# Optimization experiments

Hardware: AMD Instinct MI355X
Metric: run time of the kernel (lower is better)

The kernel has to match this reference:

```python
import math
import jax, jax.numpy as jnp
from jax import lax

D_MODEL = 1024
BATCH = 32
SEQ = 256
DEPTH = 2
DEC_BATCH = 8
DEC_SEQ = 2048
PAST_LEN = 256

GRID_W = 64
N_HEADS = 8
KV_HEADS = 2
HEAD_DIM = 64
Q_PER_KV = N_HEADS // KV_HEADS
ATTN_W = N_HEADS * HEAD_DIM
KV_W = KV_HEADS * HEAD_DIM
CONV_W = D_MODEL // 4
HYENA_W = D_MODEL // 4
MIX_W = ATTN_W + CONV_W + HYENA_W
IN_W = ATTN_W + 2 * KV_W + 2 * CONV_W + 3 * HYENA_W
WINDOW = 128
BLOCK = 128
CONV_K = 31
SHORT_K = 3
HYENA_ORDER = 2
HYENA_EMB = 33
HYENA_BANDS = (HYENA_EMB - 1) // 2
HYENA_HID = 64
D_FF = 2816
N_MOD = 9
ROPE_BASE = 10000.0
EPS = 1e-6
NEG_INF = -1e30


F32 = jnp.float32


def rmsnorm(x, g):
    xf = x.astype(F32)
    y = xf * lax.rsqrt(jnp.mean(xf * xf, axis=-1, keepdims=True) + EPS)
    return (y * g.astype(F32)).astype(x.dtype)


def layernorm(x, g, b):
    xf = x.astype(F32)
    mu = jnp.mean(xf, axis=-1, keepdims=True)
    var = jnp.mean(jnp.square(xf - mu), axis=-1, keepdims=True)
    y = (xf - mu) * lax.rsqrt(var + EPS)
    return (y * g.astype(F32) + b.astype(F32)).astype(x.dtype)


def swiglu(h, wg, wu, wd):
    return (jax.nn.silu(h @ wg) * (h @ wu)) @ wd


def depthwise_conv(x, w, b):
    k = w.shape[0]
    y = lax.conv_general_dilated(x, w[:, None, :].astype(x.dtype), (1,), ((k // 2, k // 2),),
                                 dimension_numbers=('NWC', 'WIO', 'NWC'),
                                 feature_group_count=x.shape[-1])
    return y + b


def rope_2d(x):
    L = x.shape[1]
    rows = L // GRID_W
    row = jnp.repeat(jnp.arange(rows), GRID_W)
    col = jnp.arange(rows * GRID_W) % GRID_W
    nf = HEAD_DIM // 4
    inv = ROPE_BASE ** (-jnp.arange(nf, dtype=F32) / nf)
    xf = x.astype(F32)

    def rot(xp, pos):
        ang = pos.astype(F32)[:, None] * inv[None, :]
        cos = jnp.cos(ang)[None, :, None, :]
        sin = jnp.sin(ang)[None, :, None, :]
        a, b = xp[..., :nf], xp[..., nf:]
        return jnp.concatenate([a * cos - b * sin, b * cos + a * sin], axis=-1)

    half = HEAD_DIM // 2
    out = jnp.concatenate([rot(xf[..., :half], row), rot(xf[..., half:], col)], axis=-1)
    return out.astype(x.dtype)


def context_attention(q, k, v, sink):
    B, L = q.shape[0], q.shape[1]
    nb = L // BLOCK
    qb = q.reshape(B, nb, BLOCK, KV_HEADS, Q_PER_KV, HEAD_DIM).swapaxes(0, 1)
    sk = jnp.broadcast_to(sink.astype(F32).reshape(1, KV_HEADS, Q_PER_KV, 1, 1),
                          (B, KV_HEADS, Q_PER_KV, BLOCK, 1))
    scale = HEAD_DIM ** -0.5

    def one(qblk):
        s = jnp.einsum('bqgrd,bkgd->bgrqk', qblk, k).astype(F32) * scale
        p = jax.nn.softmax(jnp.concatenate([s, sk], axis=-1), axis=-1)[..., :-1]
        return jnp.einsum('bgrqk,bkgd->bqgrd', p.astype(v.dtype), v)

    o = lax.map(one, qb)
    return o.swapaxes(0, 1).reshape(B, L, ATTN_W)


def latent_attention(q, k, v, kc, vc, sink):
    B, L = q.shape[0], q.shape[1]
    nb = L // BLOCK
    nloc = 3 * BLOCK
    qb = q.reshape(B, nb, BLOCK, KV_HEADS, Q_PER_KV, HEAD_DIM).swapaxes(0, 1)
    pad = ((0, 0), (BLOCK, BLOCK), (0, 0), (0, 0))
    kp = jnp.pad(k, pad)
    vp = jnp.pad(v, pad)
    qi = jnp.arange(BLOCK)
    kj = jnp.arange(nloc)
    band = jnp.abs(kj[None, :] - BLOCK - qi[:, None]) <= WINDOW
    sk = jnp.broadcast_to(sink.astype(F32).reshape(1, KV_HEADS, Q_PER_KV, 1, 1),
                          (B, KV_HEADS, Q_PER_KV, BLOCK, 1))
    scale = HEAD_DIM ** -0.5

    def one(args):
        qblk, b = args
        kw = lax.dynamic_slice_in_dim(kp, b * BLOCK, nloc, axis=1)
        vw = lax.dynamic_slice_in_dim(vp, b * BLOCK, nloc, axis=1)
        j = (b - 1) * BLOCK + kj
        valid = band & ((j >= 0) & (j < L))[None, :]
        s_loc = jnp.einsum('bqgrd,bkgd->bgrqk', qblk, kw).astype(F32) * scale
        s_loc = jnp.where(valid, s_loc, NEG_INF)
        s_ctx = jnp.einsum('bqgrd,bcgd->bgrqc', qblk, kc).astype(F32) * scale
        p = jax.nn.softmax(jnp.concatenate([s_loc, s_ctx, sk], axis=-1), axis=-1)
        o = jnp.einsum('bgrqk,bkgd->bqgrd', p[..., :nloc].astype(v.dtype), vw)
        o = o + jnp.einsum('bgrqc,bcgd->bqgrd', p[..., nloc:-1].astype(vc.dtype), vc)
        return o

    o = lax.map(one, (qb, jnp.arange(nb)))
    return o.swapaxes(0, 1).reshape(B, L, ATTN_W)


def conformer_conv(u, dw, dwb, lng, lnb, pw):
    a, g = jnp.split(u, 2, axis=-1)
    y = a * jax.nn.sigmoid(g)
    y = depthwise_conv(y, dw, dwb)
    y = jax.nn.silu(layernorm(y, lng, lnb))
    return y @ pw


def hyena_filters(L, w1, b1, f1, w2, b2, f2, w3, log_decay):
    t = jnp.arange(L, dtype=F32)
    tn = t / (L - 1)
    bands = jnp.linspace(1e-4, HYENA_BANDS - 1, HYENA_BANDS, dtype=F32)
    ang = 2.0 * math.pi * t[:, None] * bands[None, :] / L
    z = jnp.concatenate([tn[:, None], jnp.cos(ang), -jnp.sin(ang)], axis=-1)
    h = jnp.sin(f1.astype(F32) * (z @ w1.astype(F32) + b1.astype(F32)))
    h = jnp.sin(f2.astype(F32) * (h @ w2.astype(F32) + b2.astype(F32)))
    h = (h @ w3.astype(F32)).reshape(L, HYENA_ORDER, 2, HYENA_W)
    decay = jnp.exp(log_decay.astype(F32)).reshape(HYENA_ORDER, 2, HYENA_W)
    h = h * jnp.exp(-tn[:, None, None, None] * decay[None])
    h = h * lax.rsqrt(jnp.sum(h * h, axis=(0, 2), keepdims=True) + EPS)
    return h


def bidir_longconv(u, hf, hb):
    L, C = u.shape[1], u.shape[2]
    hc = jnp.concatenate([hf, jnp.zeros((1, C), F32), hb[1:][::-1]], axis=0)
    U = jnp.fft.rfft(u.astype(F32), n=2 * L, axis=1)
    H = jnp.fft.rfft(hc, axis=0)
    y = jnp.fft.irfft(U * H[None], n=2 * L, axis=1)[:, :L]
    return y.astype(u.dtype)


def hyena_mixer(u, sw, sb, w1, b1, f1, w2, b2, f2, w3, log_decay, bias):
    L = u.shape[1]
    u = depthwise_conv(u, sw, sb)
    vv, x1, x2 = jnp.split(u, 3, axis=-1)
    h = hyena_filters(L, w1, b1, f1, w2, b2, f2, w3, log_decay)
    y = x1 * (bidir_longconv(vv, h[:, 0, 0], h[:, 0, 1]) + bias[0] * vv)
    y = x2 * (bidir_longconv(y, h[:, 1, 0], h[:, 1, 1]) + bias[1] * y)
    return y


def token_mix(h, l, P, cache):
    B, L = h.shape[0], h.shape[1]
    z = h @ P['w_in'][l]
    o1 = ATTN_W
    o2 = o1 + KV_W
    o3 = o2 + KV_W
    o4 = o3 + 2 * CONV_W
    q = z[..., :o1].reshape(B, L, N_HEADS, HEAD_DIM)
    k = z[..., o1:o2].reshape(B, L, KV_HEADS, HEAD_DIM)
    v = z[..., o2:o3].reshape(B, L, KV_HEADS, HEAD_DIM)
    if cache is None:
        att = context_attention(q, k, v, P['attn_sink'][l])
        kv_out = (k, v)
    else:
        att = latent_attention(rope_2d(q), rope_2d(k), v, cache[0], cache[1], P['attn_sink'][l])
        kv_out = None
    conv = conformer_conv(z[..., o3:o4], P['conv_dw'][l], P['conv_dw_b'][l],
                          P['conv_ln_g'][l], P['conv_ln_b'][l], P['conv_pw'][l])
    hy = hyena_mixer(z[..., o4:], P['hy_short_w'][l], P['hy_short_b'][l],
                     P['hy_w1'][l], P['hy_b1'][l], P['hy_f1'][l],
                     P['hy_w2'][l], P['hy_b2'][l], P['hy_f2'][l],
                     P['hy_w3'][l], P['hy_log_decay'][l], P['hy_bias'][l])
    out = jnp.concatenate([att, conv, hy], axis=-1) @ P['w_out'][l]
    return out, kv_out


def trunk_layer(x, cond, l, P, cache):
    mod = (jax.nn.silu(cond) @ P['w_mod'][l] + P['b_mod'][l])[:, None, :]
    sh1, sc1, g1, sh2, sc2, g2, sh3, sc3, g3 = jnp.split(mod, N_MOD, axis=-1)
    h = rmsnorm(x, P['g_ffn1'][l]) * (1 + sc1) + sh1
    x = x + 0.5 * g1 * swiglu(h, P['w1_gate'][l], P['w1_up'][l], P['w1_down'][l])
    h = rmsnorm(x, P['g_mix'][l]) * (1 + sc2) + sh2
    m, kv = token_mix(h, l, P, cache)
    x = x + g2 * m
    h = rmsnorm(x, P['g_ffn2'][l]) * (1 + sc3) + sh3
    x = x + 0.5 * g3 * swiglu(h, P['w2_gate'][l], P['w2_up'][l], P['w2_down'][l])
    return x, kv


def setup_inputs(seed: int = 0) -> dict:
    key = jax.random.key(seed)
    keys = iter(jax.random.split(key, 48))

    def nrm(shape, std):
        return std * jax.random.normal(next(keys), shape, F32)

    def gain(shape):
        return 1.0 + nrm(shape, 0.05)

    D = D_MODEL
    cache_shape = (DEC_BATCH, DEPTH, PAST_LEN, KV_HEADS, HEAD_DIM)
    return {
        'x_prompt': nrm((BATCH, SEQ, D), 1.0),
        'x_sample': nrm((DEC_BATCH, DEC_SEQ, D), 1.0),
        'c': nrm((DEC_BATCH, D), 1.0),
        'cache_k': nrm(cache_shape, 1.0),
        'cache_v': nrm(cache_shape, 1.0),
        'c_ctx': nrm((D,), 1.0),
        'w_mod': nrm((DEPTH, D, N_MOD * D), 0.5 * D ** -0.5),
        'b_mod': nrm((DEPTH, N_MOD * D), 0.02),
        'g_ffn1': gain((DEPTH, D)),
        'g_mix': gain((DEPTH, D)),
        'g_ffn2': gain((DEPTH, D)),
        'g_final': gain((D,)),
        'w1_gate': nrm((DEPTH, D, D_FF), D ** -0.5),
        'w1_up': nrm((DEPTH, D, D_FF), D ** -0.5),
        'w1_down': nrm((DEPTH, D_FF, D), D_FF ** -0.5),
        'w2_gate': nrm((DEPTH, D, D_FF), D ** -0.5),
        'w2_up': nrm((DEPTH, D, D_FF), D ** -0.5),
        'w2_down': nrm((DEPTH, D_FF, D), D_FF ** -0.5),
        'w_in': nrm((DEPTH, D, IN_W), D ** -0.5),
        'w_out': nrm((DEPTH, MIX_W, D), MIX_W ** -0.5),
# ... rest of the reference not shown
```

## Files before the change

### kernel.hip

```cpp
#include <hip/hip_runtime.h>
#include <hip/hip_cooperative_groups.h>
#include <cstdio>
#include <cstdint>
namespace cg = cooperative_groups;

#ifndef MK_SINGLE
#define MK_SINGLE 1
#endif

constexpr int D = 1024, DFF = 2816, INW = 2048;
constexpr int MCTX = 8192, MLAT = 16384, M = MCTX + MLAT;
constexpr int LCTX = 256, LLAT = 2048;
constexpr int NCOND = 9, MODW = 9 * 1024;
constexpr int ZW = 1280;
constexpr int HYC = 768;
constexpr float EPS = 1e-6f;
constexpr float LOG2E = 1.4426950408889634f;
constexpr float QSCALE = 0.125f * LOG2E;

enum { I_XP = 0, I_XS, I_C, I_CK, I_CV, I_CCTX, I_WMOD, I_BMOD, I_GF1, I_GMIX, I_GF2, I_GFIN, I_W1G, I_W1U, I_W1D, I_W2G, I_W2U, I_W2D, I_WIN, I_WOUT, I_SINK,
       I_CDW, I_CDWB, I_CLNG, I_CLNB, I_CPW, I_HSW, I_HSB, I_HW1, I_HB1, I_HF1, I_HW2, I_HB2, I_HF2, I_HW3, I_HLD, I_HBIAS, N_IN };

constexpr size_t MiB = 1u << 20;
constexpr size_t WS_CTL = 0, CTL_ZERO_BYTES = 2 * MiB;
// ... 548 lines not shown
    for (int u = blockIdx.x; u < M / 32; u += gridDim.x) {
        const int r0 = u * 32;
        const int seq0 = r0 < MCTX ? (r0 & ~255) : MCTX + ((r0 - MCTX) & ~2047); const int seq1 = seq0 + (r0 < MCTX ? 256 : 2048);
        for (int e = tid; e < 62 * 32; e += NTHREADS) {
            const int rr = e >> 5, ch = e & 31; const int row = r0 - 15 + rr;
            float y[8];
            if (row >= seq0 && row < seq1) {
                const v4u av = *(const v4u*)(Z + (size_t)row * ZW + 768 + ch * 8), gv = *(const v4u*)(Z + (size_t)row * ZW + 1024 + ch * 8);
                const float af[8] = {bflo(av.x), bfhi(av.x), bflo(av.y), bfhi(av.y), bflo(av.z), bfhi(av.z), bflo(av.w), bfhi(av.w)};
                const float gf[8] = {bflo(gv.x), bfhi(gv.x), bflo(gv.y), bfhi(gv.y), bflo(gv.z), bfhi(gv.z), bflo(gv.w), bfhi(gv.w)};
#pragma unroll
                for (int j = 0; j < 8; ++j) y[j] = af[j] / (1.0f + __expf(-gf[j]));
            } else {
#pragma unroll
                for (int j = 0; j < 8; ++j) y[j] = 0.f;
            }
#pragma unroll
            for (int j = 0; j < 8; ++j) ybuf[rr * 256 + ch * 8 + j] = y[j];
        }
        __syncthreads();
        { const int c = tid & 255, half = tid >> 8;
          float w[31];
#pragma unroll
          for (int k = 0; k < 31; ++k) w[k] = dw[k * 256 + c];
          const float bias = dwb[c];
          for (int t = half * 16; t < half * 16 + 16; ++t) { float s = bias;
#pragma unroll
              for (int k = 0; k < 31; ++k) s += w[k] * ybuf[(t + k) * 256 + c];
              cbuf[t * 256 + c] = s; } }
        __syncthreads();
        for (int rr = wave * 4; rr < wave * 4 + 4; ++rr) {
            const f32x4 x = *(const LAS f32x4*)(cbuf + rr * 256 + lane * 4);
            const float mu = wave_sum((x[0] + x[1]) + (x[2] + x[3])) * (1.0f / 256.0f);
            const f32x4 dx = x - mu;
            const float var = wave_sum((dx[0] * dx[0] + dx[1] * dx[1]) + (dx[2] * dx[2] + dx[3] * dx[3])) * (1.0f / 256.0f);
            const float rstd = 1.0f / sqrtf(var + EPS);
            const f32x4 yv = dx * rstd * *(const f32x4*)(lng + lane * 4) + *(const f32x4*)(lnb + lane * 4);
            v2u wv; wv.x = pk2(silu_acc(yv[0]), silu_acc(yv[1])); wv.y = pk2(silu_acc(yv[2]), silu_acc(yv[3]));
            *(v2u*)(CAT + (size_t)(r0 + rr) * 1024 + 512 + lane * 4) = wv;
        }
        __syncthreads();
    }
}


typedef unsigned long long u64;
typedef u64 u64x2 __attribute__((ext_vector_type(2)));
template <int L> struct HyGeo {
    static constexpr int R = L / 128, NSTEP = L / 32, CS = 4 * L + 64, US = 2 * L + 32, OFF_U = 8 * CS;
};
template <int L>
__device__ __forceinline__ void hy_build_copies(LAS unsigned char* lds, const bf16* raw, int tid) {
    constexpr int CS = HyGeo<L>::CS;
    for (int p = tid; p < L / 4; p += NTHREADS) {
        const v4u a = *(const v4u*)(raw + 8 * p), b = *(const v4u*)(raw + 8 * p + 8);
        const unsigned w[8] = {a.x, a.y, a.z, a.w, b.x, b.y, b.z, b.w};
#pragma unroll
        for (int sg = 0; sg < 8; ++sg) { v4u o;
            if ((sg & 1) == 0) { o.x = w[sg / 2]; o.y = w[sg / 2 + 1]; o.z = w[sg / 2 + 2]; o.w = w[sg / 2 + 3]; }
            else { const int h = sg / 2; o.x = (w[h] >> 16) | (w[h + 1] << 16); o.y = (w[h + 1] >> 16) | (w[h + 2] << 16); o.z = (w[h + 2] >> 16) | (w[h + 3] << 16); o.w = (w[h + 3] >> 16) | (w[h + 4] << 16); }
            *(LAS v4u*)(lds + sg * CS + 16 * p) = o; }
    }
}
template <int L, int NB>
__device__ __forceinline__ void hy_toeplitz(LAS unsigned char* lds, int boff, f32x4 (&acc)[HyGeo<L>::R][NB > 8 ? 2 : 1], int wave, int lane) {
    constexpr int R = HyGeo<L>::R, NT = NB > 8 ? 2 : 1, NSTEP = HyGeo<L>::NSTEP, CS = HyGeo<L>::CS, US = HyGeo<L>::US;
    const int i = lane & 15, q = lane >> 4;
    const int abase = (7 - (i & 7)) * CS + 16 * ((L / 8 - 1) - (i >> 3) + q - 2 * R * wave);
    int bb[NT];
#pragma unroll
    for (int nt = 0; nt < NT; ++nt) bb[nt] = boff + ((NB > 8 ? nt * 16 + i : (i & 7))) * US + 16 * q;
    bf16x8 F[R];
#pragma unroll
    for (int e = 0; e < R; ++e) F[e] = *(const LAS bf16x8*)(lds + abase - 32 * e);
#pragma unroll
    for (int r = 0; r < R; ++r)
#pragma unroll
        for (int nt = 0; nt < NT; ++nt) acc[r][nt] = (f32x4){0.f, 0.f, 0.f, 0.f};
    for (int jo = 0; jo < NSTEP; jo += 8) {
#pragma unroll
        for (int ji = 0; ji < 8; ++ji) {
            const int j = jo + ji;
            if (j > 0) {
#pragma unroll
                for (int rr = 0; rr < 2; ++rr) { constexpr int dummy = 0; (void)dummy; const int slot = (((rr - 2 * ji) % R) + R) % R; F[slot] = *(const LAS bf16x8*)(lds + abase + 64 * j - 32 * rr); }
            }
            bf16x8 B[NT];
#pragma unroll
            for (int nt = 0; nt < NT; ++nt) B[nt] = *(const LAS bf16x8*)(lds + bb[nt] + 64 * j);
#pragma unroll
            for (int r = 0; r < R; ++r) { const int slot = (((r - 2 * ji) % R) + R) % R;
#pragma unroll
                for (int nt = 0; nt < NT; ++nt) acc[r][nt] = __builtin_amdgcn_mfma_f32_16x16x32_bf16(F[slot], B[nt], acc[r][nt], 0, 0, 0); }
        }
    }
}
__device__ __forceinline__ void sconv4(const bf16* zrow, int t, int L, float w0, float w1, float w2, float sb, float (&out)[4]) {
    const v2u z = *(const v2u*)zrow; const float zl = t > 0 ? bf2f(zrow[-1]) : 0.f, zr = t + 4 < L ? bf2f(zrow[4]) : 0.f;
    const float z0 = bflo(z.x), z1 = bfhi(z.x), z2 = bflo(z.y), z3 = bfhi(z.y);
    out[0] = sb + w0 * zl + w1 * z0 + w2 * z1; out[1] = sb + w0 * z0 + w1 * z1 + w2 * z2; out[2] = sb + w0 * z1 + w1 * z2 + w2 * z3; out[3] = sb + w0 * z2 + w1 * z3 + w2 * zr;
}
template <int L, int NB>
__device__ __forceinline__ void hyena_channel(const Args& a, int l, int c, const bf16* ZT, bf16* CAT, LAS unsigned char* lds, int tid, int wave, int lane) {
    constexpr int R = HyGeo<L>::R, NT = NB > 8 ? 2 : 1, US = HyGeo<L>::US, OFF_U = HyGeo<L>::OFF_U, OFF_Y = OFF_U + NB * US;
    constexpr bool LAT = (L == 2048); constexpr int stream = LAT ? 0 : 1; constexpr int rowbase = LAT ? MCTX : 0;
    unsigned char* ws = a.ws;
    const float* sw = a.in[I_HSW] + l * 3 * 768; const float* sb = a.in[I_HSB] + l * 768;
    __syncthreads();
    hy_build_copies<L>(lds, (const bf16*)(ws + WS_HYRAW) + ((size_t)(l * 2 + 0) * 256 + c) * 4608 + (LAT ? 0 : 4096), tid);
    { const float w0 = sw[c], w1 = sw[768 + c], w2 = sw[1536 + c], b0 = sb[c];
      for (int idx = tid; idx < NB * (L / 8); idx += NTHREADS) {
          const int b = idx / (L / 8), s0 = (idx % (L / 8)) * 8; const bf16* zrow = ZT + (size_t)c * M + rowbase + b * L + s0;
          float o0[4], o1[4]; sconv4(zrow, s0, L, w0, w1, w2, b0, o0); sconv4(zrow + 4, s0 + 4, L, w0, w1, w2, b0, o1);
          v4u w; w.x = pk2(o0[0], o0[1]); w.y = pk2(o0[2], o0[3]); w.z = pk2(o1[0], o1[1]); w.w = pk2(o1[2], o1[3]);
          *(LAS v4u*)(lds + OFF_U + b * US + 2 * s0) = w; } }
    __syncthreads();
    f32x4 acc[R][NT];
    const int i = lane & 15, q = lane >> 4;
    hy_toeplitz<L, NB>(lds, OFF_U, acc, wave, lane);
    { const float scale = 1.0f / sqrtf(((const float*)(ws + WS_SUMSQ))[((l * 2 + stream) * 2 + 0) * 256 + c] + EPS), bias = a.in[I_HBIAS][(l * 2 + 0) * 256 + c];
      const float w0 = sw[256 + c], w1 = sw[768 + 256 + c], w2 = sw[1536 + 256 + c], b0 = sb[256 + c];
#pragma unroll
      for (int nt = 0; nt < NT; ++nt) { const int b = nt * 16 + i;
          if (b < NB) {
#pragma unroll
              for (int r = 0; r < R; ++r) { const int t = 16 * (R * wave + r) + 4 * q;
                  float x1[4]; sconv4(ZT + (size_t)(256 + c) * M + rowbase + b * L + t, t, L, w0, w1, w2, b0, x1);
                  const v2u uv = *(const LAS v2u*)(lds + OFF_U + b * US + 2 * t);
                  const float y0 = x1[0] * (scale * acc[r][nt][0] + bias * bflo(uv.x)), y1 = x1[1] * (scale * acc[r][nt][1] + bias * bfhi(uv.x));
                  const float y2 = x1[2] * (scale * acc[r][nt][2] + bias * bflo(uv.y)), y3 = x1[3] * (scale * acc[r][nt][3] + bias * bfhi(uv.y));
                  v2u w; w.x = pk2(y0, y1); w.y = pk2(y2, y3); *(LAS v2u*)(lds + OFF_Y + b * US + 2 * t) = w; } } } }
    __syncthreads();
    hy_build_copies<L>(lds, (const bf16*)(ws + WS_HYRAW) + ((size_t)(l * 2 + 1) * 256 + c) * 4608 + (LAT ? 0 : 4096), tid);
    __syncthreads();
    hy_toeplitz<L, NB>(lds, OFF_Y, acc, wave, lane);
    { const float scale = 1.0f / sqrtf(((const float*)(ws + WS_SUMSQ))[((l * 2 + stream) * 2 + 1) * 256 + c] + EPS), bias = a.in[I_HBIAS][(l * 2 + 1) * 256 + c];
      const float w0 = sw[512 + c], w1 = sw[768 + 512 + c], w2 = sw[1536 + 512 + c], b0 = sb[512 + c];
#pragma unroll
      for (int nt = 0; nt < NT; ++nt) { const int b = nt * 16 + i;
          if (b < NB) {
#pragma unroll
              for (int r = 0; r < R; ++r) { const int t = 16 * (R * wave + r) + 4 * q;
                  float x2[4]; sconv4(ZT + (size_t)(512 + c) * M + rowbase + b * L + t, t, L, w0, w1, w2, b0, x2);
                  const v2u yv = *(const LAS v2u*)(lds + OFF_Y + b * US + 2 * t);
                  bf16* dst = CAT + (size_t)(rowbase + b * L + t) * 1024 + 768 + c;
                  dst[0]    = (bf16)f2bf(x2[0] * (scale * acc[r][nt][0] + bias * bflo(yv.x)));
                  dst[1024] = (bf16)f2bf(x2[1] * (scale * acc[r][nt][1] + bias * bfhi(yv.x)));
                  dst[2048] = (bf16)f2bf(x2[2] * (scale * acc[r][nt][2] + bias * bflo(yv.y)));
                  dst[3072] = (bf16)f2bf(x2[3] * (scale * acc[r][nt][3] + bias * bfhi(yv.y))); } } } }
    __syncthreads();
}

typedef float f32x16 __attribute__((ext_vector_type(16)));
__device__ __forceinline__ void attn_unit(bool lat, int b, int h, int q0, const bf16* Z, const bf16* ZT, const bf16* CKB, const bf16* CVT, float sink2, bf16* CAT, int lane) {
    const int r = lane & 31, hh = lane >> 5, g = h >> 2;
    const int L = lat ? 2048 : 256, seq0 = lat ? MCTX + b * 2048 : b * 256;
    bf16x8 qf[4];
    { const bf16* qp = Z + (size_t)(seq0 + q0 + r) * ZW + h * 64 + 8 * hh;
#pragma unroll
      for (int s = 0; s < 4; ++s) qf[s] = *(const bf16x8*)(qp + 16 * s); }
    const int kt_lo = lat ? (q0 - 128 < 0 ? 0 : q0 - 128) : 0, kt_hi = lat ? (q0 + 160 > L ? L : q0 + 160) : 256;
    const int n_local = (kt_hi - kt_lo) >> 5, n_total = n_local + (lat ? 8 : 0);
    const bf16* kloc = Z + (size_t)(seq0 + kt_lo + r) * ZW + 512 + g * 64 + 8 * hh;
    const bf16* vloc = ZT + (size_t)(768 + g * 64 + r) * M + seq0 + kt_lo + 4 * hh;
    const bf16* kctx = CKB + ((size_t)b * 256 + r) * 128 + g * 64 + 8 * hh;
    const bf16* vctx = CVT + ((size_t)b * 128 + g * 64 + r) * 256 + 4 * hh;
    f32x16 o0, o1;
#pragma unroll
    for (int e = 0; e < 16; ++e) { o0[e] = 0.f; o1[e] = 0.f; }
    float mrun = sink2, lsum = 1.0f;
    bf16x8 kf[4], vf[2][2];
#define ATT_LOAD(ti_, KF, VF) do { const int ti__ = (ti_); const bf16* kp_; const bf16* vp_; size_t vs_; \
        if (ti__ < n_local) { kp_ = kloc + (size_t)ti__ * 32 * ZW; vp_ = vloc + ti__ * 32; vs_ = (size_t)32 * M; } \
        else { kp_ = kctx + (size_t)(ti__ - n_local) * 32 * 128; vp_ = vctx + (ti__ - n_local) * 32; vs_ = (size_t)32 * 256; } \
        _Pragma("unroll") for (int s = 0; s < 4; ++s) KF[s] = *(const bf16x8*)(kp_ + 16 * s); \
        _Pragma("unroll") for (int db = 0; db < 2; ++db) _Pragma("unroll") for (int s = 0; s < 2; ++s) { u64x2 t_; t_.x = *(const u64*)(vp_ + db * vs_ + 16 * s); t_.y = *(const u64*)(vp_ + db * vs_ + 16 * s + 8); VF[db][s] = __builtin_bit_cast(bf16x8, t_); } } while (0)
    ATT_LOAD(0, kf, vf);
    for (int ti = 0; ti < n_total; ++ti) {
        bf16x8 kn[4], vn[2][2];
        if (ti + 1 < n_total) ATT_LOAD(ti + 1, kn, vn);
        else {
#pragma unroll
            for (int s = 0; s < 4; ++s) kn[s] = kf[s];
#pragma unroll
            for (int db = 0; db < 2; ++db) { vn[db][0] = vf[db][0]; vn[db][1] = vf[db][1]; } }
        f32x16 st;
#pragma unroll
        for (int e = 0; e < 16; ++e) st[e] = 0.f;
#pragma unroll
        for (int s = 0; s < 4; ++s) st = __builtin_amdgcn_mfma_f32_32x32x16_bf16(kf[s], qf[s], st, 0, 0, 0);
        if (lat && ti < n_local) {
            const int kt = kt_lo + 32 * ti;
            if (kt == q0 - 128) {
#pragma unroll
                for (int e = 0; e < 16; ++e) { const int jj = (e & 3) + 8 * (e >> 2) + 4 * hh; if (jj < r) st[e] = -1e30f; }
            } else if (kt == q0 + 128) {
#pragma unroll
                for (int e = 0; e < 16; ++e) { const int jj = (e & 3) + 8 * (e >> 2) + 4 * hh; if (jj > r) st[e] = -1e30f; }
            }
        }
        float mx = fmaxf(fmaxf(st[0], st[1]), fmaxf(st[2], st[3]));
#pragma unroll
        for (int e = 4; e < 16; e += 4) mx = fmaxf(mx, fmaxf(fmaxf(st[e], st[e + 1]), fmaxf(st[e + 2], st[e + 3])));
        mx = fmaxf(mx, __shfl_xor(mx, 32));
        const float mn = fmaxf(mrun, mx), alpha = __builtin_amdgcn_exp2f(mrun - mn); mrun = mn;
        float ps = 0.f;
#pragma unroll
        for (int e = 0; e < 16; ++e) { st[e] = __builtin_amdgcn_exp2f(st[e] - mn); ps += st[e]; }
        ps += __shfl_xor(ps, 32);
        lsum = lsum * alpha + ps;
#pragma unroll
        for (int e = 0; e < 16; ++e) { o0[e] *= alpha; o1[e] *= alpha; }
        v4u pa, pb;
        pa.x = pk2(st[0], st[1]); pa.y = pk2(st[2], st[3]); pa.z = pk2(st[4], st[5]); pa.w = pk2(st[6], st[7]);
        pb.x = pk2(st[8], st[9]); pb.y = pk2(st[10], st[11]); pb.z = pk2(st[12], st[13]); pb.w = pk2(st[14], st[15]);
        const bf16x8 p0 = __builtin_bit_cast(bf16x8, pa), p1 = __builtin_bit_cast(bf16x8, pb);
        o0 = __builtin_amdgcn_mfma_f32_32x32x16_bf16(vf[0][0], p0, o0, 0, 0, 0);
        o0 = __builtin_amdgcn_mfma_f32_32x32x16_bf16(vf[0][1], p1, o0, 0, 0, 0);
        o1 = __builtin_amdgcn_mfma_f32_32x32x16_bf16(vf[1][0], p0, o1, 0, 0, 0);
        o1 = __builtin_amdgcn_mfma_f32_32x32x16_bf16(vf[1][1], p1, o1, 0, 0, 0);
#pragma unroll
        for (int s = 0; s < 4; ++s) kf[s] = kn[s];
#pragma unroll
        for (int db = 0; db < 2; ++db) { vf[db][0] = vn[db][0]; vf[db][1] = vn[db][1]; }
    }
#undef ATT_LOAD
    const float inv = 1.0f / lsum;
    bf16* op = CAT + (size_t)(seq0 + q0 + r) * 1024 + h * 64 + 4 * hh;
#pragma unroll
    for (int g4 = 0; g4 < 4; ++g4) {
        v2u w; w.x = pk2(o0[4 * g4] * inv, o0[4 * g4 + 1] * inv); w.y = pk2(o0[4 * g4 + 2] * inv, o0[4 * g4 + 3] * inv); *(v2u*)(op + 8 * g4) = w;
        v2u x; x.x = pk2(o1[4 * g4] * inv, o1[4 * g4 + 1] * inv); x.y = pk2(o1[4 * g4 + 2] * inv, o1[4 * g4 + 3] * inv); *(v2u*)(op + 32 + 8 * g4) = x; }
}
__device__ __forceinline__ void attn_phase(const Args& a, int l, const bf16* Z, const bf16* ZT, bf16* CAT, int wave, int lane) {
    const bf16* CKB = (const bf16*)(a.ws + WS_CKB) + (size_t)l * 8 * 256 * 128; const bf16* CVT = (const bf16*)(a.ws + WS_CVT) + (size_t)l * 8 * 128 * 256;
    for (int it = blockIdx.x; it < 768; it += gridDim.x) {
        bool lat; int b, g, qp;
        if (it < 512) { lat = true; b = it >> 6; g = (it >> 5) & 1; qp = it & 31; }
        else { const int r = it - 512; lat = false; b = r >> 3; g = (r >> 2) & 1; qp = r & 3; }
        const int h = g * 4 + (wave & 3), q0 = (qp * 2 + (wave >> 2)) * 32;
        attn_unit(lat, b, h, q0, Z, ZT, CKB, CVT, a.in[I_SINK][l * 8 + h] * LOG2E, CAT, lane);
    }
}

constexpr int PH_PER_LAYER = 7, PH_FINAL = 2 + 2 * PH_PER_LAYER, N_PHASES = PH_FINAL + 1;
struct Ctx { LAS unsigned char* lds; int tid, lane, wave, G, gw, NGW, lo, hi; };
#if MK_SINGLE
#define SEAM(k) do { if (lo <= (k) && (k) + 1 < hi) xcd_barrier(bar); } while (0)
#else
#define SEAM(k) do { } while (0)
#endif
#define IN(k) (lo <= (k) && (k) < hi)
#ifndef PROBE_PH
#define PROBE_PH -1
#endif
#define RUN(k, f) do { f(); if constexpr ((k) == PROBE_PH) f(); } while (0)
template <int L>
__device__ __forceinline__ void layer_phases(const Args& a, const Ctx& c, const XcdBarrier& bar) {
    constexpr int P = 2 + L * PH_PER_LAYER;
    const int lo = c.lo, hi = c.hi, G = c.G, lane = c.lane, tid = c.tid;
    LAS unsigned char* lds = c.lds;
    unsigned char* ws = a.ws;
    float* X = a.out;
    float* newk = a.out + (size_t)M * D; float* newv = newk + 32 * 2 * 256 * 128;
    bf16* H = (bf16*)(ws + WS_H); bf16* ACT = (bf16*)(ws + WS_BIG); bf16* Z = (bf16*)(ws + WS_Z); bf16* ZT = (bf16*)(ws + WS_ZT); bf16* CAT = (bf16*)(ws + WS_CAT);
    const float* modl = (const float*)(ws + WS_MOD) + (size_t)L * 9 * 9216;
    float* SS = (float*)(ws + WS_SS); const float* BIAS = (const float*)(ws + WS_BIAS) + (size_t)L * 119808;
    { auto f_ = [&]() __attribute__((always_inline)) { if (IN(P + 0)) {
        pg8::Gemm g{H, (const bf16*)(ws + WS_WGU) + (size_t)(L * 2 + 0) * 5632 * 1024, M, 5632, 1024}; pg8::StaticOrder S; S.init(M, 5632, G, (int)blockIdx.x);
        pg8::EpiGU E{ACT, SS + (size_t)(3 * L) * M, BIAS};
        pg8::gemm_phase<pg8::EpiGU, pg8::StaticOrder, true, true>(lds, g, S, E);
    } }; RUN(P + 0, f_); }
    SEAM(P + 0);
    { auto f_ = [&]() __attribute__((always_inline)) { if (IN(P + 1)) {
        pg8::Gemm g{ACT, (const bf16*)(ws + WS_WD) + (size_t)(L * 2 + 0) * 1024 * 2816, M, 1024, 2816}; pg8::StaticOrder S; S.init(M, 1024, G, (int)blockIdx.x);
        pg8::EpiRes E{L == 0 ? a.in[I_XP] : X, L == 0 ? a.in[I_XS] : X + (size_t)MCTX * D, X, modl + 2 * 1024, H, a.in[I_GMIX] + L * 1024, modl + 4 * 1024, SS + (size_t)(3 * L + 1) * M, 0.5f};
        pg8::gemm_phase<pg8::EpiRes, pg8::StaticOrder, true, true>(lds, g, S, E);
    } }; RUN(P + 1, f_); }
    SEAM(P + 1);
    { auto f_ = [&]() __attribute__((always_inline)) { if (IN(P + 2)) {
        pg8::Gemm g{H, (const bf16*)(ws + WS_WIN) + (size_t)L * 2048 * 1024, M, 2048, 1024}; pg8::StaticOrder S; S.init(M, 2048, G, (int)blockIdx.x);
        pg8::EpiIN E{Z, ZT, newk, newv, (const float*)(ws + WS_ROPE), SS + (size_t)(3 * L + 1) * M, BIAS + 50688, L, QSCALE};
        pg8::gemm_phase<pg8::EpiIN, pg8::StaticOrder, true, true>(lds, g, S, E);
    } }; RUN(P + 2, f_); }
    SEAM(P + 2);
    { auto f_ = [&]() __attribute__((always_inline)) { if (IN(P + 3)) {
        for (int ch = blockIdx.x; ch < 256; ch += G) hyena_channel<2048, 8>(a, L, ch, ZT, CAT, lds, tid, c.wave, lane);
        if constexpr (PROBE_PH == 101 && L == 0) { for (int ch = blockIdx.x; ch < 256; ch += G) hyena_channel<2048, 8>(a, L, ch, ZT, CAT, lds, tid, c.wave, lane); }
        for (int ch = blockIdx.x; ch < 256; ch += G) hyena_channel<256, 32>(a, L, ch, ZT, CAT, lds, tid, c.wave, lane);
        if constexpr (PROBE_PH == 102 && L == 0) { for (int ch = blockIdx.x; ch < 256; ch += G) hyena_channel<256, 32>(a, L, ch, ZT, CAT, lds, tid, c.wave, lane); }
        attn_phase(a, L, Z, ZT, CAT, c.wave, lane);
        if constexpr (PROBE_PH == 103 && L == 0) attn_phase(a, L, Z, ZT, CAT, c.wave, lane);
        __syncthreads();
        conv_phase(a, L, Z, CAT, lds, tid);
        if constexpr (PROBE_PH == 104 && L == 0) conv_phase(a, L, Z, CAT, lds, tid);
    } }; RUN(P + 3, f_); }
    SEAM(P + 3);
    { auto f_ = [&]() __attribute__((always_inline)) { if (IN(P + 4)) {
        pg8::Gemm g{CAT, (const bf16*)(ws + WS_WOUT) + (size_t)L * 1024 * 1024, M, 1024, 1024}; pg8::StaticOrder S; S.init(M, 1024, G, (int)blockIdx.x);
        pg8::EpiRes E{X, X + (size_t)MCTX * D, X, modl + 5 * 1024, H, a.in[I_GF2] + L * 1024, modl + 7 * 1024, SS + (size_t)(3 * L + 2) * M, 1.0f};
        pg8::gemm_phase<pg8::EpiRes, pg8::StaticOrder, true, true>(lds, g, S, E);
    } }; RUN(P + 4, f_); }
    SEAM(P + 4);
    { auto f_ = [&]() __attribute__((always_inline)) { if (IN(P + 5)) {
        pg8::Gemm g{H, (const bf16*)(ws + WS_WGU) + (size_t)(L * 2 + 1) * 5632 * 1024, M, 5632, 1024}; pg8::StaticOrder S; S.init(M, 5632, G, (int)blockIdx.x);
        pg8::EpiGU E{ACT, SS + (size_t)(3 * L + 2) * M, BIAS + 69120};
        pg8::gemm_phase<pg8::EpiGU, pg8::StaticOrder, true, true>(lds, g, S, E);
    } }; RUN(P + 5, f_); }
    SEAM(P + 5);
    { auto f_ = [&]() __attribute__((always_inline)) { if (IN(P + 6)) {
        pg8::Gemm g{ACT, (const bf16*)(ws + WS_WD) + (size_t)(L * 2 + 1) * 1024 * 2816, M, 1024, 2816}; pg8::StaticOrder S; S.init(M, 1024, G, (int)blockIdx.x);
        pg8::EpiRes E{X, X + (size_t)MCTX * D, X, modl + 8 * 1024, L == 0 ? H : (bf16*)nullptr, a.in[I_GF1] + 1024, (const float*)(ws + WS_MOD) + 9 * 9216 + 1024, SS + (size_t)(3 * L + 3) * M, 0.5f};
        pg8::gemm_phase<pg8::EpiRes, pg8::StaticOrder, true, true>(lds, g, S, E);
    } }; RUN(P + 6, f_); }
    SEAM(P + 6);
}

__global__ void __launch_bounds__(NTHREADS, 2) mega_fwd(Args a) {
    extern __shared__ __attribute__((aligned(16))) unsigned char lds_raw[];
    Ctx c;
    c.lds = (LAS unsigned char*)lds_raw;
    c.tid = threadIdx.x; c.lane = c.tid & 63; c.wave = __builtin_amdgcn_readfirstlane(c.tid >> 6);
    c.G = gridDim.x; c.gw = blockIdx.x * NWAVES + c.wave; c.NGW = c.G * NWAVES; c.lo = a.ph_lo; c.hi = a.ph_hi;
    const int lo = c.lo, hi = c.hi;
    XcdBarrier bar; bar.bar = nullptr; bar.x = 0; bar.st = nullptr;
#if MK_SINGLE
    for (int u = c.tid; u < (LDS_BYTES - LDSCTL_OFF) / 4; u += NTHREADS) ((LAS unsigned*)(c.lds + LDSCTL_OFF))[u] = 0u;
    __syncthreads();
    bar = xcd_barrier_post((unsigned*)(a.ws + WS_CTL) + CW_BAR, (volatile LAS unsigned*)(c.lds + MISC_OFF) + 8);
    cg::grid_group grid = cg::this_grid();
#endif
    if (IN(0)) p0_prologue(a, c.lds, c.gw, c.NGW, c.wave, c.lane);
#if MK_SINGLE
    if (lo <= 0 && 1 < hi) grid.sync();
#endif
    if (IN(1)) {
        prep_phase(a.in[I_XP], a.in[I_XS], a.in[I_GF1], (const float*)(a.ws + WS_MOD), 1, (bf16*)(a.ws + WS_H), (float*)(a.ws + WS_SS), c.gw, c.NGW, c.lane);
        bias_phase(a, c.gw, c.NGW, c.lane);
        hyena_filter_phase(a, c.gw, c.NGW, c.lane);
    }
    SEAM(1);
    layer_phases<0>(a, c, bar);
    layer_phases<1>(a, c, bar);
    if (IN(PH_FINAL)) final_norm_phase(a.out, a.in[I_GFIN], (const float*)(a.ws + WS_SS) + (size_t)6 * M, c.gw, c.NGW, c.lane);
}
#undef IN
#undef SEAM

extern "C" void kernel_launch(void* const* d_in, const int* in_sizes, int n_in, void* d_out, int out_size, void* d_ws, size_t ws_size, hipStream_t stream) {
    static int grid = 0;
    if (grid == 0) {
        if (n_in != N_IN || ws_size < WS_END || out_size != M * D + 2 * 32 * 2 * 256 * 128) { fprintf(stderr, "kernel_launch: unexpected shapes (n_in %d, ws %zu, out %d)\n", n_in, ws_size, out_size); grid = -1; return; }
        int dev = 0, cus = 0, per_cu = 0;
        if (hipGetDevice(&dev) != hipSuccess || hipDeviceGetAttribute(&cus, hipDeviceAttributeMultiprocessorCount, dev) != hipSuccess) { grid = -1; return; }
        if (hipFuncSetAttribute((const void*)mega_fwd, hipFuncAttributeMaxDynamicSharedMemorySize, LDS_BYTES) != hipSuccess) { fprintf(stderr, "kernel_launch: hipFuncSetAttribute failed\n"); grid = -1; return; }
        if (hipOccupancyMaxActiveBlocksPerMultiprocessor(&per_cu, (const void*)mega_fwd, NTHREADS, LDS_BYTES) != hipSuccess || per_cu < 1) { fprintf(stderr, "kernel_launch: occupancy query says %d\n", per_cu); per_cu = 1; }
        (void)hipGetLastError();
        grid = cus;
    }
    if (grid < 0) return;
    (void)hipMemsetAsync((char*)d_ws + WS_CTL, 0, CTL_ZERO_BYTES, stream);
    Args a{};
    for (int i = 0; i < N_IN; ++i) a.in[i] = (const float*)d_in[i];
    a.out = (float*)d_out; a.ws = (unsigned char*)d_ws;
#if MK_SINGLE
    a.ph_lo = 0; a.ph_hi = N_PHASES;
    void* args[] = {&a};
    hipError_t e = hipLaunchCooperativeKernel((const void*)mega_fwd, dim3(grid), dim3(NTHREADS), args, LDS_BYTES, stream);
    if (e != hipSuccess) fprintf(stderr, "cooperative launch failed: %s (grid %d)\n", hipGetErrorString(e), grid);
#else
    for (int ph = 0; ph < N_PHASES; ++ph) {
        a.ph_lo = ph; a.ph_hi = ph + 1;
        hipLaunchKernelGGL(mega_fwd, dim3(grid), dim3(NTHREADS), LDS_BYTES, stream, a);
    }
#endif
}
```

Baseline: 3.218 ms.

## Stage shared K/V tiles in LDS across waves for windowed attention

Before this, each wave loaded its own K and V fragments straight from global memory. Now the 8 waves of a block, which cover 4 heads of one KV group and 2 query sub-blocks, cooperatively load each 32-key K/V tile into double-buffered padded LDS. Each wave then reads its MFMA operands from LDS and skips tiles outside its own window. The aim is to cut redundant global/L2 traffic by sharing the tiles, at the cost of a block-wide barrier on every tile step and some extra LDS traffic.

```diff
diff --git a/kernel.hip b/kernel.hip
--- a/kernel.hip
+++ b/kernel.hip
@@ -724,94 +724,91 @@
 }
 
 typedef float f32x16 __attribute__((ext_vector_type(16)));
-__device__ __forceinline__ void attn_unit(bool lat, int b, int h, int q0, const bf16* Z, const bf16* ZT, const bf16* CKB, const bf16* CVT, float sink2, bf16* CAT, int lane) {
-    const int r = lane & 31, hh = lane >> 5, g = h >> 2;
-    const int L = lat ? 2048 : 256, seq0 = lat ? MCTX + b * 2048 : b * 256;
-    bf16x8 qf[4];
-    { const bf16* qp = Z + (size_t)(seq0 + q0 + r) * ZW + h * 64 + 8 * hh;
-#pragma unroll
-      for (int s = 0; s < 4; ++s) qf[s] = *(const bf16x8*)(qp + 16 * s); }
-    const int kt_lo = lat ? (q0 - 128 < 0 ? 0 : q0 - 128) : 0, kt_hi = lat ? (q0 + 160 > L ? L : q0 + 160) : 256;
-    const int n_local = (kt_hi - kt_lo) >> 5, n_total = n_local + (lat ? 8 : 0);
-    const bf16* kloc = Z + (size_t)(seq0 + kt_lo + r) * ZW + 512 + g * 64 + 8 * hh;
-    const bf16* vloc = ZT + (size_t)(768 + g * 64 + r) * M + seq0 + kt_lo + 4 * hh;
-    const bf16* kctx = CKB + ((size_t)b * 256 + r) * 128 + g * 64 + 8 * hh;
-    const bf16* vctx = CVT + ((size_t)b * 128 + g * 64 + r) * 256 + 4 * hh;
-    f32x16 o0, o1;
-#pragma unroll
-    for (int e = 0; e < 16; ++e) { o0[e] = 0.f; o1[e] = 0.f; }
-    float mrun = sink2, lsum = 1.0f;
-    bf16x8 kf[4], vf[2][2];
-#define ATT_LOAD(ti_, KF, VF) do { const int ti__ = (ti_); const bf16* kp_; const bf16* vp_; size_t vs_; \
-        if (ti__ < n_local) { kp_ = kloc + (size_t)ti__ * 32 * ZW; vp_ = vloc + ti__ * 32; vs_ = (size_t)32 * M; } \
-        else { kp_ = kctx + (size_t)(ti__ - n_local) * 32 * 128; vp_ = vctx + (ti__ - n_local) * 32; vs_ = (size_t)32 * 256; } \
-        _Pragma("unroll") for (int s = 0; s < 4; ++s) KF[s] = *(const bf16x8*)(kp_ + 16 * s); \
-        _Pragma("unroll") for (int db = 0; db < 2; ++db) _Pragma("unroll") for (int s = 0; s < 2; ++s) { u64x2 t_; t_.x = *(const u64*)(vp_ + db * vs_ + 16 * s); t_.y = *(const u64*)(vp_ + db * vs_ + 16 * s + 8); VF[db][s] = __builtin_bit_cast(bf16x8, t_); } } while (0)
-    ATT_LOAD(0, kf, vf);
-    for (int ti = 0; ti < n_total; ++ti) {
-        bf16x8 kn[4], vn[2][2];
-        if (ti + 1 < n_total) ATT_LOAD(ti + 1, kn, vn);
-        else {
-#pragma unroll
-            for (int s = 0; s < 4; ++s) kn[s] = kf[s];
-#pragma unroll
-            for (int db = 0; db < 2; ++db) { vn[db][0] = vf[db][0]; vn[db][1] = vf[db][1]; } }
-        f32x16 st;
-#pragma unroll
-        for (int e = 0; e < 16; ++e) st[e] = 0.f;
-#pragma unroll
-        for (int s = 0; s < 4; ++s) st = __builtin_amdgcn_mfma_f32_32x32x16_bf16(kf[s], qf[s], st, 0, 0, 0);
-        if (lat && ti < n_local) {
+constexpr int ATT_KP = 144, ATT_VP = 80, ATT_KB = 32 * ATT_KP, ATT_BUF = ATT_KB + 64 * ATT_VP;
+__device__ __forceinline__ void attn_phase(const Args& a, int l, const bf16* Z, const bf16* ZT, bf16* CAT, LAS unsigned char* lds, int tid, int wave, int lane) {
+    const bf16* CKB = (const bf16*)(a.ws + WS_CKB) + (size_t)l * 8 * 256 * 128; const bf16* CVT = (const bf16*)(a.ws + WS_CVT) + (size_t)l * 8 * 128 * 256;
+    const int r = lane & 31, hh = lane >> 5;
+    for (int it = blockIdx.x; it < 768; it += gridDim.x) {
+        bool lat; int b, g, qb;
+        if (it < 512) { lat = true; b = it >> 6; g = (it >> 5) & 1; qb = it & 31; }
+        else { const int rr = it - 512; lat = false; b = rr >> 3; g = (rr >> 2) & 1; qb = rr & 3; }
+        const int h = g * 4 + (wave & 3), q0 = qb * 64 + 32 * (wave >> 2);
+        const int L = lat ? 2048 : 256, seq0 = lat ? MCTX + b * 2048 : b * 256;
+        const int kt_lo = lat ? (qb * 64 - 128 < 0 ? 0 : qb * 64 - 128) : 0, kt_hi = lat ? (qb * 64 + 192 > L ? L : qb * 64 + 192) : 256;
+        const int n_local = (kt_hi - kt_lo) >> 5, n_total = n_local + (lat ? 8 : 0);
+        const bool isk = tid < 256; const int t2 = tid & 255;
+        const bf16* src_loc = isk ? Z + (size_t)(seq0 + kt_lo + (t2 >> 3)) * ZW + 512 + g * 64 + (t2 & 7) * 8 : ZT + (size_t)(768 + g * 64 + (t2 >> 2)) * M + seq0 + kt_lo + (t2 & 3) * 8;
+        const bf16* src_ctx = isk ? CKB + ((size_t)b * 256 + (t2 >> 3)) * 128 + g * 64 + (t2 & 7) * 8 : CVT + ((size_t)b * 128 + g * 64 + (t2 >> 2)) * 256 + (t2 & 3) * 8;
+        const size_t step_loc = isk ? (size_t)32 * ZW : 32, step_ctx = isk ? (size_t)32 * 128 : 32;
+        const int dst = isk ? (t2 >> 3) * ATT_KP + (t2 & 7) * 16 : ATT_KB + (t2 >> 2) * ATT_VP + ((t2 & 3) >> 1) * 32 + ((t2 & 3) & 1) * 8;
+#define ATT_GLOAD(ti_) (*(const v4u*)((ti_) < n_local ? src_loc + (size_t)(ti_) * step_loc : src_ctx + (size_t)((ti_) - n_local) * step_ctx))
+#define ATT_LSTORE(buf_, v_) do { LAS unsigned char* p_ = lds + (buf_) * ATT_BUF + dst; if (isk) *(LAS v4u*)p_ = (v_); else { v2u lo_, hi_; lo_.x = (v_).x; lo_.y = (v_).y; hi_.x = (v_).z; hi_.y = (v_).w; *(LAS v2u*)p_ = lo_; *(LAS v2u*)(p_ + 16) = hi_; } } while (0)
+        bf16x8 qf[4];
+        { const bf16* qp = Z + (size_t)(seq0 + q0 + r) * ZW + h * 64 + 8 * hh;
+#pragma unroll
+          for (int s = 0; s < 4; ++s) qf[s] = *(const bf16x8*)(qp + 16 * s); }
+        f32x16 o0, o1;
+#pragma unroll
+        for (int e = 0; e < 16; ++e) { o0[e] = 0.f; o1[e] = 0.f; }
+        float mrun = a.in[I_SINK][l * 8 + h] * LOG2E, lsum = 1.0f;
+        __syncthreads();
+        { const v4u g0 = ATT_GLOAD(0); ATT_LSTORE(0, g0); }
+        __syncthreads();
+        for (int ti = 0; ti < n_total; ++ti) {
+            v4u gn = {0u, 0u, 0u, 0u};
+            if (ti + 1 < n_total) gn = ATT_GLOAD(ti + 1);
             const int kt = kt_lo + 32 * ti;
-            if (kt == q0 - 128) {
-#pragma unroll
-                for (int e = 0; e < 16; ++e) { const int jj = (e & 3) + 8 * (e >> 2) + 4 * hh; if (jj < r) st[e] = -1e30f; }
-            } else if (kt == q0 + 128) {
-#pragma unroll
-                for (int e = 0; e < 16; ++e) { const int jj = (e & 3) + 8 * (e >> 2) + 4 * hh; if (jj > r) st[e] = -1e30f; }
+            const bool active = !lat || ti >= n_local || (kt >= q0 - 128 && kt <= q0 + 128);
+            if (active) {
+                const LAS unsigned char* kb = lds + (ti & 1) * ATT_BUF + r * ATT_KP + 16 * hh;
+                const LAS unsigned char* vb = lds + (ti & 1) * ATT_BUF + ATT_KB + r * ATT_VP + 16 * hh;
+                f32x16 st;
+#pragma unroll
+                for (int e = 0; e < 16; ++e) st[e] = 0.f;
+#pragma unroll
+                for (int s = 0; s < 4; ++s) st = __builtin_amdgcn_mfma_f32_32x32x16_bf16(*(const LAS bf16x8*)(kb + 32 * s), qf[s], st, 0, 0, 0);
+                const bf16x8 v00 = *(const LAS bf16x8*)(vb), v01 = *(const LAS bf16x8*)(vb + 32), v10 = *(const LAS bf16x8*)(vb + 32 * ATT_VP), v11 = *(const LAS bf16x8*)(vb + 32 * ATT_VP + 32);
+                if (lat && ti < n_local) {
+                    if (kt == q0 - 128) {
+#pragma unroll
+                        for (int e = 0; e < 16; ++e) { const int jj = (e & 3) + 8 * (e >> 2) + 4 * hh; if (jj < r) st[e] = -1e30f; }
+                    } else if (kt == q0 + 128) {
+#pragma unroll
+                        for (int e = 0; e < 16; ++e) { const int jj = (e & 3) + 8 * (e >> 2) + 4 * hh; if (jj > r) st[e] = -1e30f; }
+                    }
+                }
+                float mx = fmaxf(fmaxf(st[0], st[1]), fmaxf(st[2], st[3]));
+#pragma unroll
+                for (int e = 4; e < 16; e += 4) mx = fmaxf(mx, fmaxf(fmaxf(st[e], st[e + 1]), fmaxf(st[e + 2], st[e + 3])));
+                mx = fmaxf(mx, __shfl_xor(mx, 32));
+                const float mn = fmaxf(mrun, mx), alpha = __builtin_amdgcn_exp2f(mrun - mn); mrun = mn;
+                float ps = 0.f;
+#pragma unroll
+                for (int e = 0; e < 16; ++e) { st[e] = __builtin_amdgcn_exp2f(st[e] - mn); ps += st[e]; }
+                ps += __shfl_xor(ps, 32);
+                lsum = lsum * alpha + ps;
+#pragma unroll
+                for (int e = 0; e < 16; ++e) { o0[e] *= alpha; o1[e] *= alpha; }
+                v4u pa, pb;
+                pa.x = pk2(st[0], st[1]); pa.y = pk2(st[2], st[3]); pa.z = pk2(st[4], st[5]); pa.w = pk2(st[6], st[7]);
+                pb.x = pk2(st[8], st[9]); pb.y = pk2(st[10], st[11]); pb.z = pk2(st[12], st[13]); pb.w = pk2(st[14], st[15]);
+                const bf16x8 p0 = __builtin_bit_cast(bf16x8, pa), p1 = __builtin_bit_cast(bf16x8, pb);
+                o0 = __builtin_amdgcn_mfma_f32_32x32x16_bf16(v00, p0, o0, 0, 0, 0);
+                o0 = __builtin_amdgcn_mfma_f32_32x32x16_bf16(v01, p1, o0, 0, 0, 0);
+                o1 = __builtin_amdgcn_mfma_f32_32x32x16_bf16(v10, p0, o1, 0, 0, 0);
+                o1 = __builtin_amdgcn_mfma_f32_32x32x16_bf16(v11, p1, o1, 0, 0, 0);
             }
-        }
-        float mx = fmaxf(fmaxf(st[0], st[1]), fmaxf(st[2], st[3]));
-#pragma unroll
-        for (int e = 4; e < 16; e += 4) mx = fmaxf(mx, fmaxf(fmaxf(st[e], st[e + 1]), fmaxf(st[e + 2], st[e + 3])));
-        mx = fmaxf(mx, __shfl_xor(mx, 32));
-        const float mn = fmaxf(mrun, mx), alpha = __builtin_amdgcn_exp2f(mrun - mn); mrun = mn;
-        float ps = 0.f;
-#pragma unroll
-        for (int e = 0; e < 16; ++e) { st[e] = __builtin_amdgcn_exp2f(st[e] - mn); ps += st[e]; }
-        ps += __shfl_xor(ps, 32);
-        lsum = lsum * alpha + ps;
-#pragma unroll
-        for (int e = 0; e < 16; ++e) { o0[e] *= alpha; o1[e] *= alpha; }
-        v4u pa, pb;
-        pa.x = pk2(st[0], st[1]); pa.y = pk2(st[2], st[3]); pa.z = pk2(st[4], st[5]); pa.w = pk2(st[6], st[7]);
-        pb.x = pk2(st[8], st[9]); pb.y = pk2(st[10], st[11]); pb.z = pk2(st[12], st[13]); pb.w = pk2(st[14], st[15]);
-        const bf16x8 p0 = __builtin_bit_cast(bf16x8, pa), p1 = __builtin_bit_cast(bf16x8, pb);
-        o0 = __builtin_amdgcn_mfma_f32_32x32x16_bf16(vf[0][0], p0, o0, 0, 0, 0);
-        o0 = __builtin_amdgcn_mfma_f32_32x32x16_bf16(vf[0][1], p1, o0, 0, 0, 0);
-        o1 = __builtin_amdgcn_mfma_f32_32x32x16_bf16(vf[1][0], p0, o1, 0, 0, 0);
-        o1 = __builtin_amdgcn_mfma_f32_32x32x16_bf16(vf[1][1], p1, o1, 0, 0, 0);
-#pragma unroll
-        for (int s = 0; s < 4; ++s) kf[s] = kn[s];
-#pragma unroll
-        for (int db = 0; db < 2; ++db) { vf[db][0] = vn[db][0]; vf[db][1] = vn[db][1]; }
-    }
-#undef ATT_LOAD
-    const float inv = 1.0f / lsum;
-    bf16* op = CAT + (size_t)(seq0 + q0 + r) * 1024 + h * 64 + 4 * hh;
-#pragma unroll
-    for (int g4 = 0; g4 < 4; ++g4) {
-        v2u w; w.x = pk2(o0[4 * g4] * inv, o0[4 * g4 + 1] * inv); w.y = pk2(o0[4 * g4 + 2] * inv, o0[4 * g4 + 3] * inv); *(v2u*)(op + 8 * g4) = w;
-        v2u x; x.x = pk2(o1[4 * g4] * inv, o1[4 * g4 + 1] * inv); x.y = pk2(o1[4 * g4 + 2] * inv, o1[4 * g4 + 3] * inv); *(v2u*)(op + 32 + 8 * g4) = x; }
-}
-__device__ __forceinline__ void attn_phase(const Args& a, int l, const bf16* Z, const bf16* ZT, bf16* CAT, int wave, int lane) {
-    const bf16* CKB = (const bf16*)(a.ws + WS_CKB) + (size_t)l * 8 * 256 * 128; const bf16* CVT = (const bf16*)(a.ws + WS_CVT) + (size_t)l * 8 * 128 * 256;
-    for (int it = blockIdx.x; it < 768; it += gridDim.x) {
-        bool lat; int b, g, qp;
-        if (it < 512) { lat = true; b = it >> 6; g = (it >> 5) & 1; qp = it & 31; }
-        else { const int r = it - 512; lat = false; b = r >> 3; g = (r >> 2) & 1; qp = r & 3; }
-        const int h = g * 4 + (wave & 3), q0 = (qp * 2 + (wave >> 2)) * 32;
-        attn_unit(lat, b, h, q0, Z, ZT, CKB, CVT, a.in[I_SINK][l * 8 + h] * LOG2E, CAT, lane);
+            if (ti + 1 < n_total) ATT_LSTORE((ti + 1) & 1, gn);
+            __syncthreads();
+        }
+#undef ATT_GLOAD
+#undef ATT_LSTORE
+        const float inv = 1.0f / lsum;
+        bf16* op = CAT + (size_t)(seq0 + q0 + r) * 1024 + h * 64 + 4 * hh;
+#pragma unroll
+        for (int g4 = 0; g4 < 4; ++g4) {
+            v2u w; w.x = pk2(o0[4 * g4] * inv, o0[4 * g4 + 1] * inv); w.y = pk2(o0[4 * g4 + 2] * inv, o0[4 * g4 + 3] * inv); *(v2u*)(op + 8 * g4) = w;
+            v2u x; x.x = pk2(o1[4 * g4] * inv, o1[4 * g4 + 1] * inv); x.y = pk2(o1[4 * g4 + 2] * inv, o1[4 * g4 + 3] * inv); *(v2u*)(op + 32 + 8 * g4) = x; }
     }
 }
 
@@ -861,8 +858,8 @@
         if constexpr (PROBE_PH == 101 && L == 0) { for (int ch = blockIdx.x; ch < 256; ch += G) hyena_channel<2048, 8>(a, L, ch, ZT, CAT, lds, tid, c.wave, lane); }
         for (int ch = blockIdx.x; ch < 256; ch += G) hyena_channel<256, 32>(a, L, ch, ZT, CAT, lds, tid, c.wave, lane);
         if constexpr (PROBE_PH == 102 && L == 0) { for (int ch = blockIdx.x; ch < 256; ch += G) hyena_channel<256, 32>(a, L, ch, ZT, CAT, lds, tid, c.wave, lane); }
-        attn_phase(a, L, Z, ZT, CAT, c.wave, lane);
-        if constexpr (PROBE_PH == 103 && L == 0) attn_phase(a, L, Z, ZT, CAT, c.wave, lane);
+        attn_phase(a, L, Z, ZT, CAT, lds, tid, c.wave, lane);
+        if constexpr (PROBE_PH == 103 && L == 0) attn_phase(a, L, Z, ZT, CAT, lds, tid, c.wave, lane);
         __syncthreads();
         conv_phase(a, L, Z, CAT, lds, tid);
         if constexpr (PROBE_PH == 104 && L == 0) conv_phase(a, L, Z, CAT, lds, tid);
```

New measurement: 3.071 ms. 1.05x faster.
